# Kernel tuning notes

Measured on AMD Instinct MI355X. Metric: run time of the kernel, lower is better.

## Reference

```python
import numpy as np
import jax
import jax.numpy as jnp
from jax import lax


D_MODEL = 1024
BATCH = 2
SEQ = 16384
DEPTH = 2
DEC_BATCH = 32
DEC_SEQ = 2048

HEAD_DIM = 64
ATTN_SCALE = HEAD_DIM ** -0.5
A_HEADS = D_MODEL // 2 // HEAD_DIM
A_WIDTH = A_HEADS * HEAD_DIM
A_BRANCHES = ((128, 1), (512, 4), (2048, 16))
A_BLOCK = 128
B_GROUPS = 4
B_WINDOWS = (2, 4, 8, 16)
B_WIDTH = D_MODEL // 2
B_GROUP_DIM = B_WIDTH // B_GROUPS
EVEN_IN = 3 * A_WIDTH + B_WIDTH
EVEN_MIX = A_WIDTH + B_WIDTH
C_HEADS = D_MODEL // HEAD_DIM
C_WIDTH = C_HEADS * HEAD_DIM
GRID_W = 64
NA_ROWS = 8
NA_COLS = 16
T5_BUCKETS = 32
T5_MAX_DIST = 1024
D_FF = -(-8 * D_MODEL // (3 * 256)) * 256
N_EVEN = (DEPTH + 1) // 2
N_ODD = DEPTH // 2
NEG = -1e30
EPS = 1e-6


def rms_norm(x, g):
    xf = x.astype(jnp.float32)
    y = xf * lax.rsqrt(jnp.mean(xf * xf, axis=-1, keepdims=True) + EPS)
    return (y * g.astype(jnp.float32)).astype(x.dtype)


def modulate(h, shift, scale):
    return h * (1 + scale[:, None, :]) + shift[:, None, :]


def t5_bucket(rel):
    nb = T5_BUCKETS // 2
    max_exact = nb // 2
    ret = (rel > 0).astype(np.int32) * nb
    n = np.abs(rel)
    large = max_exact + (np.log(np.maximum(n, 1) / max_exact) / np.log(T5_MAX_DIST / max_exact)
                         * (nb - max_exact)).astype(np.int32)
    large = np.minimum(large, nb - 1)
    return (ret + np.where(n < max_exact, n, large)).astype(np.int32)


def dilated_branch(q, k, v, t5_table, window, dilation):
    b, L, h, dh = q.shape
    r = (window // 2) // dilation
    Ls = L // dilation

    def to_sub(t):
        return t.reshape(b, Ls, dilation, h, dh).transpose(0, 2, 1, 3, 4).reshape(b * dilation, Ls, h, dh)

    qs, ks, vs = to_sub(q), to_sub(k), to_sub(v)
    bq = min(A_BLOCK, Ls)
    nb = -(-Ls // bq)
    Lp = nb * bq
    kw = bq + 2 * r
    qs = jnp.pad(qs, ((0, 0), (0, Lp - Ls), (0, 0), (0, 0)))
    pad_k = ((0, 0), (r, Lp - Ls + r), (0, 0), (0, 0))
    ks = jnp.pad(ks, pad_k)
    vs = jnp.pad(vs, pad_k)
    idx = np.arange(nb)[:, None] * bq + np.arange(kw)[None, :]
    kb = ks[:, idx]
    vb = vs[:, idx]
    qb = qs.reshape(-1, nb, bq, h, dh)
    rel = np.arange(kw)[None, :] - r - np.arange(bq)[:, None]
    kpos = idx - r
    valid = (np.abs(rel) <= r)[None] & ((kpos >= 0) & (kpos < Ls))[:, None, :]
    bias = jnp.transpose(t5_table[t5_bucket(rel * dilation)], (2, 0, 1)).astype(jnp.float32)
    s = jnp.einsum('nbqhd,nbkhd->nbhqk', qb, kb, preferred_element_type=jnp.float32) * ATTN_SCALE + bias
    s = jnp.where(valid[None, :, None], s, NEG)
    m = jnp.max(s, axis=-1)
    p = jnp.exp(s - m[..., None])
    den = jnp.sum(p, axis=-1)
    o = jnp.einsum('nbhqk,nbkhd->nbqhd', p.astype(vb.dtype), vb, preferred_element_type=jnp.float32)
    o = o / jnp.transpose(den, (0, 1, 3, 2))[..., None]
    lse = jnp.transpose(m + jnp.log(den), (0, 1, 3, 2))
    o = o.reshape(b, dilation, Lp, h, dh)[:, :, :Ls].transpose(0, 2, 1, 3, 4).reshape(b, L, h, dh)
    lse = lse.reshape(b, dilation, Lp, h)[:, :, :Ls].transpose(0, 2, 1, 3).reshape(b, L, h)
    return o, lse


def multiscale_pool(u, w_grp, scale):
    b, L, _ = u.shape
    ug = u.reshape(b, L, B_GROUPS, B_GROUP_DIM)
    t = np.arange(L)
    outs = []
    for g, w in enumerate(B_WINDOWS):
        ch = ug[:, :, g].astype(jnp.float32)
        cs = jnp.concatenate([jnp.zeros((b, 1, B_GROUP_DIM), jnp.float32), jnp.cumsum(ch, axis=1)], axis=1)
        lo = np.clip(t - w // 2, 0, L)
        hi = np.clip(t + w // 2, 0, L)
        cnt = (hi - lo).astype(np.float32)
        mean = (cs[:, hi] - cs[:, lo]) / cnt[None, :, None]
        outs.append(mean - ch)
    pooled = jnp.stack(outs, axis=2)
    y = jnp.einsum('blgc,gcd->blgd', pooled, w_grp.astype(jnp.float32))
    y = y * scale.astype(jnp.float32).reshape(B_GROUPS, B_GROUP_DIM)
    return y.reshape(b, L, B_WIDTH).astype(u.dtype)


def even_mixer(h, w_in, w_out, pool_w, pool_scale, t5_table):
    b, L, _ = h.shape
    z = h @ w_in
    q, k, v, u = jnp.split(z, [A_WIDTH, 2 * A_WIDTH, 3 * A_WIDTH], axis=-1)
    q = q.reshape(b, L, A_HEADS, HEAD_DIM)
    k = k.reshape(b, L, A_HEADS, HEAD_DIM)
    v = v.reshape(b, L, A_HEADS, HEAD_DIM)
    outs, lses = [], []
    for window, dilation in A_BRANCHES:
        o, l = dilated_branch(q, k, v, t5_table, window, dilation)
        outs.append(o)
        lses.append(l)
    wts = jax.nn.softmax(jnp.stack(lses, axis=0), axis=0)
    ya = jnp.sum(wts[..., None] * jnp.stack(outs, axis=0), axis=0)
    ya = ya.reshape(b, L, A_WIDTH).astype(h.dtype)
    yb = multiscale_pool(u, pool_w, pool_scale)
    return jnp.concatenate([ya, yb], axis=-1) @ w_out


def neighbourhood_attn(q, k, v, rpb):
    b, L, h, dh = q.shape
    rows = L // GRID_W
    kh = min(NA_ROWS, rows)
    kw = NA_COLS
    qg = q.reshape(b, rows, GRID_W, h, dh)
    kg = k.reshape(b, rows, GRID_W, h, dh)
    vg = v.reshape(b, rows, GRID_W, h, dh)
    c = np.arange(GRID_W)
    cstart = np.clip(c - kw // 2, 0, GRID_W - kw)
    colmask = (c[None, :] >= cstart[:, None]) & (c[None, :] < cstart[:, None] + kw)
    coloff = np.clip(c[None, :] - c[:, None] + NA_COLS - 1, 0, 2 * NA_COLS - 2)

    def row_block(r):
        rs = jnp.clip(r - kh // 2, 0, rows - kh)
        qr = lax.dynamic_index_in_dim(qg, r, axis=1, keepdims=False)
        kr = lax.dynamic_slice_in_dim(kg, rs, kh, axis=1)
        vr = lax.dynamic_slice_in_dim(vg, rs, kh, axis=1)
        rowoff = rs + jnp.arange(kh) - r + (NA_ROWS - 1)
        bias = jnp.take(rpb, rowoff, axis=1)[:, :, coloff]
        bias = jnp.transpose(bias, (0, 2, 1, 3)).astype(jnp.float32)
        s = jnp.einsum('bqhd,bikhd->bhqik', qr, kr, preferred_element_type=jnp.float32) * ATTN_SCALE + bias
        s = jnp.where(colmask[:, None, :], s, NEG)
        p = jax.nn.softmax(s.reshape(b, h, GRID_W, kh * GRID_W), axis=-1)
        return jnp.einsum('bhqn,bnhd->bqhd', p.astype(vr.dtype), vr.reshape(b, kh * GRID_W, h, dh))

    out = lax.map(row_block, jnp.arange(rows))
    return jnp.transpose(out, (1, 0, 2, 3, 4)).reshape(b, L, h * dh)


def odd_mixer(h, w_qkv, w_out, rpb):
    b, L, _ = h.shape
    q, k, v = jnp.split(h @ w_qkv, 3, axis=-1)
    q = q.reshape(b, L, C_HEADS, HEAD_DIM)
    k = k.reshape(b, L, C_HEADS, HEAD_DIM)
    v = v.reshape(b, L, C_HEADS, HEAD_DIM)
    return neighbourhood_attn(q, k, v, rpb).astype(h.dtype) @ w_out


def swiglu(h, w_gate, w_up, w_down):
    return (jax.nn.silu(h @ w_gate) * (h @ w_up)) @ w_down


def setup_inputs(seed: int = 0) -> dict:
    key = jax.random.key(seed)
    ks = jax.random.split(key, 20)
    f32 = jnp.float32

    def nrm(k, shape, s):
        return jax.random.normal(k, shape, f32) * s

    return {
        'x_prompt': nrm(ks[0], (BATCH, SEQ, D_MODEL), 1.0),
        'x_sample': nrm(ks[1], (DEC_BATCH, DEC_SEQ, D_MODEL), 1.0),
        'c_prompt': nrm(ks[2], (BATCH, D_MODEL), 1.0),
        'c_sample': nrm(ks[3], (DEC_BATCH, D_MODEL), 1.0),
        'norm_g': 1.0 + nrm(ks[4], (DEPTH, 4, D_MODEL), 0.05),
        'ada_w': nrm(ks[5], (DEPTH, D_MODEL, 6 * D_MODEL), 0.5 * D_MODEL ** -0.5),
        'ada_b': nrm(ks[6], (DEPTH, 6 * D_MODEL), 0.02),
        'ffn_w_gate': nrm(ks[7], (DEPTH, D_MODEL, D_FF), D_MODEL ** -0.5),
        'ffn_w_up': nrm(ks[8], (DEPTH, D_MODEL, D_FF), D_MODEL ** -0.5),
        'ffn_w_down': nrm(ks[9], (DEPTH, D_FF, D_MODEL), D_FF ** -0.5),
        'even_w_in': nrm(ks[10], (N_EVEN, D_MODEL, EVEN_IN), D_MODEL ** -0.5),
        'even_w_out': nrm(ks[11], (N_EVEN, EVEN_MIX, D_MODEL), EVEN_MIX ** -0.5),
        'pool_w': nrm(ks[12], (N_EVEN, B_GROUPS, B_GROUP_DIM, B_GROUP_DIM), B_GROUP_DIM ** -0.5),
        'pool_scale': 1.0 + nrm(ks[13], (N_EVEN, B_WIDTH), 0.1),
        't5_table': nrm(ks[14], (T5_BUCKETS, A_HEADS), 0.5),
        'odd_w_qkv': nrm(ks[15], (N_ODD, D_MODEL, 3 * C_WIDTH), D_MODEL ** -0.5),
        'odd_w_out': nrm(ks[16], (N_ODD, C_WIDTH, D_MODEL), C_WIDTH ** -0.5),
        'odd_rpb': nrm(ks[17], (N_ODD, C_HEADS, 2 * NA_ROWS - 1, 2 * NA_COLS - 1), 0.5),
    }


def reference(x_prompt, x_sample, c_prompt, c_sample, norm_g, ada_w, ada_b, ffn_w_gate, ffn_w_up,
              ffn_w_down, even_w_in, even_w_out, pool_w, pool_scale, t5_table, odd_w_qkv, odd_w_out, odd_rpb):
    def trunk(x, c):
        for layer in range(DEPTH):
            mod = jax.nn.silu(c) @ ada_w[layer] + ada_b[layer]
            sh1, sc1, g1, sh2, sc2, g2 = jnp.split(mod, 6, axis=-1)
            g = norm_g[layer]
            h = modulate(rms_norm(x, g[0]), sh1, sc1)
            i = layer // 2
            if layer % 2 == 0:
                y = even_mixer(h, even_w_in[i], even_w_out[i], pool_w[i], pool_scale[i], t5_table)
            else:
                y = odd_mixer(h, odd_w_qkv[i], odd_w_out[i], odd_rpb[i])
            x = x + g1[:, None, :] * rms_norm(y, g[1])
            h = modulate(rms_norm(x, g[2]), sh2, sc2)
            y = swiglu(h, ffn_w_gate[layer], ffn_w_up[layer], ffn_w_down[layer])
            x = x + g2[:, None, :] * rms_norm(y, g[3])
        return x

    y_prompt = trunk(x_prompt, c_prompt)
    y_sample = trunk(x_sample, c_sample)
    return (y_prompt, y_sample)
```

## Files before the change

### kernel.hip

```cpp
#include <hip/hip_runtime.h>
#include <hip/hip_cooperative_groups.h>
#include <cstdio>
#include <cstdint>
namespace cg = cooperative_groups;

#ifndef MK_COOP
#define MK_COOP 1
#endif

#define LAS __attribute__((address_space(3)))
typedef unsigned short bf16_t;
typedef short bf16x8 __attribute__((ext_vector_type(8)));
typedef short s16x4 __attribute__((ext_vector_type(4)));
typedef float f32x4 __attribute__((ext_vector_type(4)));
typedef float f32x16 __attribute__((ext_vector_type(16)));
typedef unsigned u32x4 __attribute__((ext_vector_type(4)));
typedef unsigned u32x2 __attribute__((ext_vector_type(2)));

namespace pg8 {
constexpr int BM = 256, BK = 64, HALF = 128, HTB = HALF * BK * 2, STAGE_BYTES = 8 * HTB, NXCD = 8, WGM = 8;
__host__ __device__ __forceinline__ int lds_byte(int r, int c) { const int st = (r >> 4) * 2 + (c >> 5), rr = r & 15, cc = c & 31, ob = rr * 64 + cc * 2; return st * 1024 + (ob ^ (((ob >> 9) & 1) << 5)); }
__host__ __device__ __forceinline__ void stage_rc(int b, int& R, int& C) { const int st = b / 1024, sb = b % 1024, swz = sb ^ (((sb >> 9) & 1) << 5); R = (st >> 1) * 16 + swz / 64; C = (st & 1) * 32 + (swz % 64) / 2; }
__host__ __device__ __forceinline__ int perm32(int rho) { const int n = rho >> 4, i = rho & 15; return 8 * (i >> 2) + 4 * n + (i & 3); }

struct Unit { int pm, pn; };
struct Gemm { const bf16_t* A; const bf16_t* Bt; int M, N, K; };

struct StaticOrder {
    int nM, nN, nwg, G, c;
    __host__ __device__ void init(int M, int N, int G_, int c_) { nM = M / BM; nN = N / BM; nwg = nM * nN; G = G_; c = c_; }
    __host__ __device__ bool next(int i, Unit& u) const {
        const long L = (long)i * G + c; if (L >= nwg) return false;
        int wgid = (int)L; { const int q = nwg / NXCD, r = nwg % NXCD, xcd = wgid % NXCD, off = wgid / NXCD; wgid = (xcd < r ? xcd * (q + 1) : r * (q + 1) + (xcd - r) * q) + off; }
        const int nig = WGM * nN, gid = wgid / nig, fm = gid * WGM, gsz = (nM - fm) < WGM ? (nM - fm) : WGM;
        u.pm = fm + ((wgid % nig) % gsz); u.pn = (wgid % nig) / gsz; return true;
    }
    __device__ __forceinline__ void a_ready(const Unit&) const {}
    __device__ __forceinline__ void done(const Unit&) const {}
};

__device__ __forceinline__ unsigned cvt_pk_bf16(float lo, float hi) { unsigned r; asm volatile("v_cvt_pk_bf16_f32 %0, %1, %2" : "=v"(r) : "v"(lo), "v"(hi)); return r; }

struct EpiBf16 {
    static constexpr bool PERM = true, AFTER_DRAIN = false;
    bf16_t* O; int ldc;
    __device__ __forceinline__ void operator()(const f32x4 (&acc)[2][2][4][2], const Unit& u, int wr, int wc, int fr, int fq) const {
        const int row0 = u.pm * BM + wr * 64 + fr; const int col0 = u.pn * BM + wc * 32 + 8 * fq;
#pragma unroll
        for (int ai = 0; ai < 2; ++ai)
#pragma unroll
            for (int m = 0; m < 4; ++m) { bf16_t* rowp = O + (size_t)(row0 + ai * HALF + m * 16) * ldc + col0;
#pragma unroll
                for (int bj = 0; bj < 2; ++bj) { const f32x4 v0 = acc[ai][bj][m][0], v1 = acc[ai][bj][m][1];
                    u32x4 w; w.x = cvt_pk_bf16(v0[0], v0[1]); w.y = cvt_pk_bf16(v0[2], v0[3]); w.z = cvt_pk_bf16(v1[0], v1[1]); w.w = cvt_pk_bf16(v1[2], v1[3]);
                    *(u32x4*)(rowp + bj * HALF) = w; } }
    }
};
struct EpiSwiglu {
    static constexpr bool PERM = true, AFTER_DRAIN = false;
    bf16_t* O; int ldc;
// ... 259 lines not shown
            const int nch = it & 15, cch = it >> 4, g = cch >> 4, c0 = (cch & 15) * 8, n = nch * 64 + lane;
            float acc[8];
#pragma unroll
            for (int j = 0; j < 8; ++j) acc[j] = 0.f;
            for (int d = 0; d < 128; ++d) {
                const float w = wo[(size_t)(512 + 128 * g + d) * D + n] * psc[128 * g + d];
#pragma unroll
                for (int j = 0; j < 8; ++j) acc[j] += pw[((size_t)g * 128 + c0 + j) * 128 + d] * w;
            }
            u32x4 o; o.x = pk2(acc[0], acc[1]); o.y = pk2(acc[2], acc[3]); o.z = pk2(acc[4], acc[5]); o.w = pk2(acc[6], acc[7]);
            *(u32x4*)(WT + (size_t)n * D + 512 + 128 * g + c0) = o;
        }
    }
}

template <bool HAS_Y, bool WRITE_X, bool WRITE_H>
__device__ __forceinline__ void norm_pass(const float* xa, const float* xb, const bf16_t* Y, const float* gate, const float* gny,
                                          float* xout, bf16_t* H, const float* sh, const float* sc, const float* gnh, int lane, int wave) {
    const int gw = blockIdx.x * NWAVES + wave, NGW = gridDim.x * NWAVES;
    for (int m = gw; m < T; m += NGW) {
        const int b = batch_of(m);
        const float* xrow = (m < TP) ? xa + (size_t)m * D : xb + (size_t)(m - TP) * D;
        f32x4 x[4];
#pragma unroll
        for (int j = 0; j < 4; ++j) x[j] = *(const f32x4*)(xrow + 4 * lane + 256 * j);
        if constexpr (HAS_Y) {
            f32x4 y[4]; float ss = 0.f;
#pragma unroll
            for (int j = 0; j < 4; ++j) { const u32x2 w = *(const u32x2*)(Y + (size_t)m * D + 4 * lane + 256 * j);
                y[j] = (f32x4){bf_lo(w.x), bf_hi(w.x), bf_lo(w.y), bf_hi(w.y)}; ss += (y[j][0] * y[j][0] + y[j][1] * y[j][1]) + (y[j][2] * y[j][2] + y[j][3] * y[j][3]); }
            const float rstd = 1.0f / sqrtf(wave_sum(ss) * (1.0f / D) + EPS);
#pragma unroll
            for (int j = 0; j < 4; ++j) { const f32x4 gt = *(const f32x4*)(gate + (size_t)b * 6144 + 4 * lane + 256 * j); const f32x4 gn = *(const f32x4*)(gny + 4 * lane + 256 * j);
                x[j] = x[j] + gt * (y[j] * rstd * gn); }
        }
        if constexpr (WRITE_X) {
#pragma unroll
            for (int j = 0; j < 4; ++j) *(f32x4*)(xout + (size_t)m * D + 4 * lane + 256 * j) = x[j];
        }
        if constexpr (WRITE_H) {
            float ss = 0.f;
#pragma unroll
            for (int j = 0; j < 4; ++j) ss += (x[j][0] * x[j][0] + x[j][1] * x[j][1]) + (x[j][2] * x[j][2] + x[j][3] * x[j][3]);
            const float rstd = 1.0f / sqrtf(wave_sum(ss) * (1.0f / D) + EPS);
#pragma unroll
            for (int j = 0; j < 4; ++j) { const int col = 4 * lane + 256 * j;
                const f32x4 gn = *(const f32x4*)(gnh + col), s1 = *(const f32x4*)(sc + (size_t)b * 6144 + col), s0 = *(const f32x4*)(sh + (size_t)b * 6144 + col);
                const f32x4 h = (x[j] * rstd * gn) * (1.0f + s1) + s0;
                u32x2 w; w.x = pk2(h[0], h[1]); w.y = pk2(h[2], h[3]); *(u32x2*)(H + (size_t)m * D + col) = w; }
        }
    }
}

template <class F>
__device__ __forceinline__ void attn_wave(const bf16_t* Z, int pitch, int qcol, int kcol, int vcol, int nblk, const F& f,
                                          LAS unsigned char* vt, int lane, bf16_t* O, int opitch, int ocol, float* lse_out, int lse_stride) {
    const int q = lane & 31, hi = lane >> 5;
    const int qtok = f.qtok(q);
    bf16x8 qf[4];
    { const bf16_t* qp = Z + (size_t)qtok * pitch + qcol + 8 * hi;
#pragma unroll
      for (int ks = 0; ks < 4; ++ks) qf[ks] = *(const bf16x8*)(qp + 16 * ks); }
    f32x16 o0, o1;
#pragma unroll
    for (int r = 0; r < 16; ++r) { o0[r] = 0.f; o1[r] = 0.f; }
    float m = NEGF, l = 0.f;
    const unsigned tr_addr = (unsigned)(size_t)vt + (unsigned)((4 * hi + ((lane & 15) >> 2)) * 192 + 32 * ((lane >> 4) & 1) + 8 * (lane & 3));
    for (int kb = 0; kb < nblk; ++kb) {
        bf16x8 kf[4];
        { const bf16_t* kp = Z + (size_t)f.ktok(kb, q) * pitch + kcol + 8 * hi;
#pragma unroll
          for (int ks = 0; ks < 4; ++ks) kf[ks] = *(const bf16x8*)(kp + 16 * ks); }
        u32x4 vv[4];
#pragma unroll
        for (int i = 0; i < 4; ++i) { const int row = (lane >> 3) + 8 * i; vv[i] = *(const u32x4*)(Z + (size_t)f.ktok(kb, row) * pitch + vcol + 8 * (lane & 7)); }
#pragma unroll
        for (int i = 0; i < 4; ++i) { const int row = (lane >> 3) + 8 * i; *(LAS u32x4*)(vt + row * 192 + 16 * (lane & 7)) = vv[i]; }
        f32x16 s;
#pragma unroll
        for (int r = 0; r < 16; ++r) s[r] = 0.f;
#pragma unroll
        for (int ks = 0; ks < 4; ++ks) s = __builtin_amdgcn_mfma_f32_32x32x16_bf16(kf[ks], qf[ks], s, 0, 0, 0);
        float mb = NEGF;
#pragma unroll
        for (int r = 0; r < 16; ++r) { const int key = (r & 3) + 8 * (r >> 2) + 4 * hi; s[r] = f.score(kb, key, q, s[r]); mb = fmaxf(mb, s[r]); }
        mb = fmaxf(mb, __shfl_xor(mb, 32));
        const float mn = fmaxf(m, mb);
        const float alpha = __expf(m - mn);
        float ps = 0.f;
#pragma unroll
        for (int r = 0; r < 16; ++r) { const float p = (s[r] > -1e29f) ? __expf(s[r] - mn) : 0.f; s[r] = p; ps += p; }
        ps += __shfl_xor(ps, 32);
        l = l * alpha + ps; m = mn;
#pragma unroll
        for (int r = 0; r < 16; ++r) { o0[r] *= alpha; o1[r] *= alpha; }
        bf16x8 pf[2];
#pragma unroll
        for (int j = 0; j < 2; ++j) { u32x4 w; w.x = pk2(s[8 * j], s[8 * j + 1]); w.y = pk2(s[8 * j + 2], s[8 * j + 3]); w.z = pk2(s[8 * j + 4], s[8 * j + 5]); w.w = pk2(s[8 * j + 6], s[8 * j + 7]);
            pf[j] = __builtin_bit_cast(bf16x8, w); }
        s16x4 a00, a01, a10, a11, b00, b01, b10, b11;
        asm volatile("s_waitcnt lgkmcnt(0)\n\t"
                     "ds_read_b64_tr_b16 %0, %8 offset:0\n\t"
                     "ds_read_b64_tr_b16 %1, %8 offset:1536\n\t"
                     "ds_read_b64_tr_b16 %2, %8 offset:3072\n\t"
                     "ds_read_b64_tr_b16 %3, %8 offset:4608\n\t"
                     "ds_read_b64_tr_b16 %4, %8 offset:64\n\t"
                     "ds_read_b64_tr_b16 %5, %8 offset:1600\n\t"
                     "ds_read_b64_tr_b16 %6, %8 offset:3136\n\t"
                     "ds_read_b64_tr_b16 %7, %8 offset:4672\n\t"
                     "s_waitcnt lgkmcnt(0)"
                     : "=&v"(a00), "=&v"(a01), "=&v"(a10), "=&v"(a11), "=&v"(b00), "=&v"(b01), "=&v"(b10), "=&v"(b11) : "v"(tr_addr) : "memory");
        const bf16x8 va0 = __builtin_shufflevector(a00, a01, 0, 1, 2, 3, 4, 5, 6, 7), va1 = __builtin_shufflevector(a10, a11, 0, 1, 2, 3, 4, 5, 6, 7);
        const bf16x8 vb0 = __builtin_shufflevector(b00, b01, 0, 1, 2, 3, 4, 5, 6, 7), vb1 = __builtin_shufflevector(b10, b11, 0, 1, 2, 3, 4, 5, 6, 7);
        o0 = __builtin_amdgcn_mfma_f32_32x32x16_bf16(va0, pf[0], o0, 0, 0, 0);
        o0 = __builtin_amdgcn_mfma_f32_32x32x16_bf16(va1, pf[1], o0, 0, 0, 0);
        o1 = __builtin_amdgcn_mfma_f32_32x32x16_bf16(vb0, pf[0], o1, 0, 0, 0);
        o1 = __builtin_amdgcn_mfma_f32_32x32x16_bf16(vb1, pf[1], o1, 0, 0, 0);
    }
    const float inv = 1.0f / l;
    bf16_t* op = O + (size_t)qtok * opitch + ocol + 4 * hi;
#pragma unroll
    for (int g4 = 0; g4 < 4; ++g4) {
        u32x2 w0; w0.x = pk2(o0[4 * g4] * inv, o0[4 * g4 + 1] * inv); w0.y = pk2(o0[4 * g4 + 2] * inv, o0[4 * g4 + 3] * inv);
        u32x2 w1; w1.x = pk2(o1[4 * g4] * inv, o1[4 * g4 + 1] * inv); w1.y = pk2(o1[4 * g4 + 2] * inv, o1[4 * g4 + 3] * inv);
        *(u32x2*)(op + 8 * g4) = w0; *(u32x2*)(op + 32 + 8 * g4) = w1;
    }
    if (lse_out != nullptr && hi == 0) lse_out[(size_t)qtok * lse_stride] = m + __logf(l);
}

struct DilF {
    int seq0, Ls, dsh, rho, s0; const LAS float* lut;
    __device__ __forceinline__ int qtok(int q) const { return seq0 + ((s0 + q) << dsh) + rho; }
    __device__ __forceinline__ int ktok(int kb, int k) const { int sk = s0 - 64 + 32 * kb + k; sk = sk < 0 ? 0 : (sk > Ls - 1 ? Ls - 1 : sk); return seq0 + (sk << dsh) + rho; }
    __device__ __forceinline__ float score(int kb, int key, int q, float s) const {
        const int rel = -64 + 32 * kb + key - q, sk = s0 + q + rel; const bool valid = (rel >= -64) && (rel <= 64) && (sk >= 0) && (sk < Ls);
        int idx = rel + 64; idx = idx < 0 ? 0 : (idx > 128 ? 128 : idx);
        return valid ? s * 0.125f + lut[idx] : NEGF; }
};
struct NaF {
    int seq0, r, rs, qh; const LAS float* rpb;
    __device__ __forceinline__ int qtok(int q) const { return seq0 + r * 64 + 32 * qh + q; }
    __device__ __forceinline__ int ktok(int kb, int k) const { return seq0 + (rs + (kb >> 1)) * 64 + 32 * (kb & 1) + k; }
    __device__ __forceinline__ float score(int kb, int key, int q, float s) const {
        const int kc = 32 * (kb & 1) + key, qc = 32 * qh + q; int cs = qc - 8; cs = cs < 0 ? 0 : (cs > 48 ? 48 : cs);
        const bool valid = (kc >= cs) && (kc < cs + 16); const int rowoff = rs + (kb >> 1) - r + 7; int co = kc - qc + 15; co = co < 0 ? 0 : (co > 30 ? 30 : co);
        return valid ? s * 0.125f + rpb[rowoff * 31 + co] : NEGF; }
};

__device__ __forceinline__ void seq_of(int tok0, int& seq0, int& L) { if (tok0 < TP) { seq0 = tok0 & ~(LP - 1); L = LP; } else { seq0 = TP + ((tok0 - TP) & ~(LSM - 1)); L = LSM; } }

__device__ __forceinline__ void dilated_phase(const Args& a, LAS unsigned char* lds, int tid, int lane, int wave) {
    LAS float* lut = (LAS float*)(lds + 49152);
    for (int i = tid; i < 3 * 8 * 129; i += NTHR) { const int br = i / 1032, rem = i % 1032, h = rem / 129, j = rem % 129; lut[i] = a.in[14][T5B[br][j] * 8 + h]; }
    __syncthreads();
    LAS unsigned char* vt = lds + wave * 6144;
    const bf16_t* Z = (const bf16_t*)(a.ws + WS_Z);
    const int gw = blockIdx.x * NWAVES + wave, NGW = gridDim.x * NWAVES;
    constexpr int NT = (T / 512) * 8 * 3 * 16;
    for (int task = gw; task < NT; task += NGW) {
        const int i = task & 15; int rest = task >> 4; const int br = rest % 3; rest /= 3; const int h = rest & 7, chunk = rest >> 3;
        int seq0, L; seq_of(chunk * 512, seq0, L);
        const int off = chunk * 512 - seq0, dsh = 2 * br;
        DilF f; f.seq0 = seq0; f.Ls = L >> dsh; f.dsh = dsh; f.rho = i >> (4 - dsh); f.s0 = (off >> dsh) + 32 * (i & ((16 >> dsh) - 1)); f.lut = lut + (br * 8 + h) * 129;
        bf16_t* O = (bf16_t*)(a.ws + (br < 2 ? WS_OB01 + (size_t)br * T * 512 * 2 : WS_OB2));
        float* lse = (float*)(a.ws + WS_LSE) + (size_t)br * T * 8 + h;
        attn_wave(Z, EVEN_IN, h * 64, 512 + h * 64, 1024 + h * 64, 5, f, vt, lane, O, 512, h * 64, lse, 8);
    }
}

__device__ __forceinline__ void combine_pool_phase(const Args& a, int lane, int wave) {
    const bf16_t* Z = (const bf16_t*)(a.ws + WS_Z);
    const bf16_t* OB0 = (const bf16_t*)(a.ws + WS_OB01); const bf16_t* OB1 = OB0 + (size_t)T * 512; const bf16_t* OB2 = (const bf16_t*)(a.ws + WS_OB2);
    const float* LSE = (const float*)(a.ws + WS_LSE);
    bf16_t* MX = (bf16_t*)(a.ws + WS_MX);
    const int gw = blockIdx.x * NWAVES + wave, NGW = gridDim.x * NWAVES;
    for (int t = gw; t < T; t += NGW) {
        const int h = lane >> 3;
        const float l0 = LSE[(size_t)t * 8 + h], l1 = LSE[((size_t)T + t) * 8 + h], l2 = LSE[((size_t)2 * T + t) * 8 + h];
        const float mx = fmaxf(l0, fmaxf(l1, l2));
        float w0 = __expf(l0 - mx), w1 = __expf(l1 - mx), w2 = __expf(l2 - mx);
        const float inv = 1.0f / (w0 + w1 + w2); w0 *= inv; w1 *= inv; w2 *= inv;
        const u32x4 a0 = *(const u32x4*)(OB0 + (size_t)t * 512 + 8 * lane), a1 = *(const u32x4*)(OB1 + (size_t)t * 512 + 8 * lane), a2 = *(const u32x4*)(OB2 + (size_t)t * 512 + 8 * lane);
        u32x4 o;
#pragma unroll
        for (int j = 0; j < 4; ++j) { const float lo = w0 * bf_lo(a0[j]) + w1 * bf_lo(a1[j]) + w2 * bf_lo(a2[j]); const float hi = w0 * bf_hi(a0[j]) + w1 * bf_hi(a1[j]) + w2 * bf_hi(a2[j]); o[j] = pk2(lo, hi); }
        *(u32x4*)(MX + (size_t)t * D + 8 * lane) = o;
        int seq0, L; seq_of(t, seq0, L);
        const int tl = t - seq0, half = 1 << (lane >> 4);
        const int lo_t = (tl - half) < 0 ? 0 : (tl - half), hi_t = (tl + half) > L ? L : (tl + half);
        float sum[8];
#pragma unroll
        for (int j = 0; j < 8; ++j) sum[j] = 0.f;
        for (int tt = lo_t; tt < hi_t; ++tt) { const u32x4 u = *(const u32x4*)(Z + (size_t)(seq0 + tt) * EVEN_IN + 1536 + 8 * lane);
#pragma unroll
            for (int j = 0; j < 4; ++j) { sum[2 * j] += bf_lo(u[j]); sum[2 * j + 1] += bf_hi(u[j]); } }
        const float rc = 1.0f / (float)(hi_t - lo_t);
        const u32x4 uc = *(const u32x4*)(Z + (size_t)t * EVEN_IN + 1536 + 8 * lane);
        u32x4 p;
#pragma unroll
        for (int j = 0; j < 4; ++j) p[j] = pk2(sum[2 * j] * rc - bf_lo(uc[j]), sum[2 * j + 1] * rc - bf_hi(uc[j]));
        *(u32x4*)(MX + (size_t)t * D + 512 + 8 * lane) = p;
    }
}

__device__ __forceinline__ void na_phase(const Args& a, LAS unsigned char* lds, int tid, int lane, int wave) {
    LAS float* rpb = (LAS float*)(lds + 49152);
    for (int i = tid; i < 16 * 15 * 31; i += NTHR) rpb[i] = a.in[17][i];
    __syncthreads();
    LAS unsigned char* vt = lds + wave * 6144;
    const bf16_t* Z = (const bf16_t*)(a.ws + WS_Z);
    bf16_t* MX = (bf16_t*)(a.ws + WS_MX);
    const int gw = blockIdx.x * NWAVES + wave, NGW = gridDim.x * NWAVES;
    constexpr int NT = (T / 32) * 16;
    for (int task = gw; task < NT; task += NGW) {
        const int h = task & 15, tok0 = (task >> 4) * 32;
        int seq0, L; seq_of(tok0, seq0, L);
        const int off = tok0 - seq0, rows = L >> 6, r = off >> 6;
        int rs = r - 4; rs = rs < 0 ? 0 : (rs > rows - 8 ? rows - 8 : rs);
        NaF f; f.seq0 = seq0; f.r = r; f.rs = rs; f.qh = (off >> 5) & 1; f.rpb = rpb + h * 465;
        attn_wave(Z, QKV, h * 64, 1024 + h * 64, 2048 + h * 64, 16, f, vt, lane, MX, D, h * 64, nullptr, 0);
    }
}

constexpr int NPHASE = 17;
__global__ void __launch_bounds__(NTHR, 2) mega_fwd(Args a) {
    extern __shared__ __attribute__((aligned(16))) unsigned char lds_raw[];
    LAS unsigned char* lds = (LAS unsigned char*)lds_raw;
    const int tid = threadIdx.x, lane = tid & 63, wave = __builtin_amdgcn_readfirstlane(tid >> 6);
    const int G = gridDim.x;
    unsigned char* ws = a.ws;
    float* mod = (float*)(ws + WS_MOD);
    const float* ng = a.in[4];
    bf16_t* H = (bf16_t*)(ws + WS_H); bf16_t* Zb = (bf16_t*)(ws + WS_Z); bf16_t* MX = (bf16_t*)(ws + WS_MX);
    float* out = a.out;
    const int lo = a.ph_lo, hi = a.ph_hi;
#define IN(k) (lo <= (k) && (k) < hi)
#define SEAM(k) do { if (IN(k) && IN((k) + 1)) { cg::this_grid().sync(); } } while (0)
#define MODV(layer, sel) (mod + (size_t)(layer) * NBATCH * 6144 + (sel) * 1024)
#define NGV(layer, sel) (ng + ((layer) * 4 + (sel)) * 1024)
#define GEMM(Ap, Btp, N_, K_, EPI) do { pg8::Gemm g{Ap, Btp, T, N_, K_}; pg8::StaticOrder S; S.init(T, N_, G, (int)blockIdx.x); \
        pg8::gemm_phase<decltype(EPI), pg8::StaticOrder, true, true>(lds, g, S, EPI); } while (0)

    if (IN(0)) { p0_prologue(a, lds, tid, lane, wave); } SEAM(0);
    if (IN(1)) { norm_pass<false, false, true>(a.in[0], a.in[1], nullptr, nullptr, nullptr, nullptr, H, MODV(0, 0), MODV(0, 1), NGV(0, 0), lane, wave); } SEAM(1);
    if (IN(2)) { pg8::EpiBf16 E{Zb, EVEN_IN}; GEMM(H, (const bf16_t*)(ws + WS_WIN), EVEN_IN, D, E); } SEAM(2);
    if (IN(3)) { dilated_phase(a, lds, tid, lane, wave); } SEAM(3);
    if (IN(4)) { combine_pool_phase(a, lane, wave); } SEAM(4);
    if (IN(5)) { pg8::EpiBf16 E{H, D}; GEMM(MX, (const bf16_t*)(ws + WS_WOUT0), D, D, E); } SEAM(5);
    if (IN(6)) { norm_pass<true, true, true>(a.in[0], a.in[1], H, MODV(0, 2), NGV(0, 1), out, H, MODV(0, 3), MODV(0, 4), NGV(0, 2), lane, wave); } SEAM(6);
    if (IN(7)) { pg8::EpiSwiglu E{Zb, DFF}; GEMM(H, (const bf16_t*)(ws + WS_WGU), NGU, D, E); } SEAM(7);
    if (IN(8)) { pg8::EpiBf16 E{H, D}; GEMM(Zb, (const bf16_t*)(ws + WS_WD), D, DFF, E); } SEAM(8);
    if (IN(9)) { norm_pass<true, true, true>(out, out + (size_t)TP * D, H, MODV(0, 5), NGV(0, 3), out, H, MODV(1, 0), MODV(1, 1), NGV(1, 0), lane, wave); } SEAM(9);
    if (IN(10)) { pg8::EpiBf16 E{Zb, QKV}; GEMM(H, (const bf16_t*)(ws + WS_WQKV), QKV, D, E); } SEAM(10);
    if (IN(11)) { na_phase(a, lds, tid, lane, wave); } SEAM(11);
    if (IN(12)) { pg8::EpiBf16 E{H, D}; GEMM(MX, (const bf16_t*)(ws + WS_WOUT1), D, D, E); } SEAM(12);
    if (IN(13)) { norm_pass<true, true, true>(out, out + (size_t)TP * D, H, MODV(1, 2), NGV(1, 1), out, H, MODV(1, 3), MODV(1, 4), NGV(1, 2), lane, wave); } SEAM(13);
    if (IN(14)) { pg8::EpiSwiglu E{Zb, DFF}; GEMM(H, (const bf16_t*)(ws + WS_WGU) + (size_t)NGU * D, NGU, D, E); } SEAM(14);
    if (IN(15)) { pg8::EpiBf16 E{H, D}; GEMM(Zb, (const bf16_t*)(ws + WS_WD) + (size_t)D * DFF, D, DFF, E); } SEAM(15);
    if (IN(16)) { norm_pass<true, true, false>(out, out + (size_t)TP * D, H, MODV(1, 5), NGV(1, 3), out, nullptr, nullptr, nullptr, nullptr, lane, wave); }
#undef IN
#undef SEAM
}

extern "C" void kernel_launch(void* const* d_in, const int* in_sizes, int n_in, void* d_out, int out_size, void* d_ws, size_t ws_size, hipStream_t stream) {
    static int grid = 0;
    if (grid == 0) {
        if (n_in != 18 || out_size != T * D || ws_size < WS_END) { fprintf(stderr, "kernel_launch: unexpected shapes: n_in %d out %d ws %zu (need %zu)\n", n_in, out_size, ws_size, (size_t)WS_END); grid = -1; return; }
        int dev = 0, cus = 0, per_cu = 0;
        if (hipGetDevice(&dev) != hipSuccess || hipDeviceGetAttribute(&cus, hipDeviceAttributeMultiprocessorCount, dev) != hipSuccess) { grid = -1; return; }
        if (hipFuncSetAttribute((const void*)mega_fwd, hipFuncAttributeMaxDynamicSharedMemorySize, LDS_BYTES) != hipSuccess) { fprintf(stderr, "kernel_launch: hipFuncSetAttribute failed\n"); grid = -1; return; }
        if (hipOccupancyMaxActiveBlocksPerMultiprocessor(&per_cu, (const void*)mega_fwd, NTHR, LDS_BYTES) != hipSuccess || per_cu < 1) { fprintf(stderr, "kernel_launch: occupancy query says %d\n", per_cu); per_cu = 1; }
        (void)hipGetLastError();
        grid = cus * per_cu;
    }
    if (grid < 0) return;
    Args a{};
    for (int i = 0; i < 18; ++i) a.in[i] = (const float*)d_in[i];
    a.out = (float*)d_out; a.ws = (unsigned char*)d_ws;
#if MK_COOP
    a.ph_lo = 0; a.ph_hi = NPHASE;
    void* args[] = {&a};
    hipError_t e = hipLaunchCooperativeKernel((const void*)mega_fwd, dim3(grid), dim3(NTHR), args, LDS_BYTES, stream);
    if (e != hipSuccess) fprintf(stderr, "cooperative launch failed: %s (grid %d)\n", hipGetErrorString(e), grid);
#else
    for (int p = 0; p < NPHASE; ++p) { a.ph_lo = p; a.ph_hi = p + 1; hipLaunchKernelGGL(mega_fwd, dim3(grid), dim3(NTHR), LDS_BYTES, stream, a); }
#endif
}
```

Measured before the change: 7.600 ms.

## Streamline windowed attention: exp2 softmax, lazy rescale, KV prefetch, tighter NA blocks

Rewrites the attention inner loop used by the dilated and neighborhood phases. The log2e factor is folded into the query scale and bias tables so the loop can use exp2. The running max is only rescaled when it grows by more than a threshold, and masking work is skipped for interior blocks. K/V loads for the next block are prefetched into registers. The neighborhood phase is re-tiled from 16 key blocks to 12 with 16-column groups, and tasks are mapped per XCD by head. It also adds a PROBE_REP macro that can repeat phases for timing; it defaults to off. The risks are extra register pressure from the prefetch and added complexity in the masking paths.

```diff
diff --git a/kernel.hip b/kernel.hip
--- a/kernel.hip
+++ b/kernel.hip
@@ -6,6 +6,9 @@
 
 #ifndef MK_COOP
 #define MK_COOP 1
+#endif
+#ifndef PROBE_REP
+#define PROBE_REP 0
 #endif
 
 #define LAS __attribute__((address_space(3)))
@@ -371,8 +374,10 @@
     }
 }
 
-template <class F>
-__device__ __forceinline__ void attn_wave(const bf16_t* Z, int pitch, int qcol, int kcol, int vcol, int nblk, const F& f,
+constexpr float LOG2E = 1.4426950408889634f, LN2 = 0.6931471805599453f;
+constexpr float QSCALE = 0.125f * LOG2E;
+template <int NBLK, int UF, class F>
+__device__ __forceinline__ void attn_wave(const bf16_t* Z, int pitch, int qcol, int kcol, int vcol, const F& f,
                                           LAS unsigned char* vt, int lane, bf16_t* O, int opitch, int ocol, float* lse_out, int lse_stride) {
     const int q = lane & 31, hi = lane >> 5;
     const int qtok = f.qtok(q);
@@ -385,14 +390,15 @@
     for (int r = 0; r < 16; ++r) { o0[r] = 0.f; o1[r] = 0.f; }
     float m = NEGF, l = 0.f;
     const unsigned tr_addr = (unsigned)(size_t)vt + (unsigned)((4 * hi + ((lane & 15) >> 2)) * 192 + 32 * ((lane >> 4) & 1) + 8 * (lane & 3));
-    for (int kb = 0; kb < nblk; ++kb) {
-        bf16x8 kf[4];
-        { const bf16_t* kp = Z + (size_t)f.ktok(kb, q) * pitch + kcol + 8 * hi;
-#pragma unroll
-          for (int ks = 0; ks < 4; ++ks) kf[ks] = *(const bf16x8*)(kp + 16 * ks); }
-        u32x4 vv[4];
-#pragma unroll
-        for (int i = 0; i < 4; ++i) { const int row = (lane >> 3) + 8 * i; vv[i] = *(const u32x4*)(Z + (size_t)f.ktok(kb, row) * pitch + vcol + 8 * (lane & 7)); }
+    bf16x8 kf[4]; u32x4 vv[4];
+#define ATT_LOADKV(KB, KF, VV) do { const bf16_t* kp_ = Z + (size_t)f.ktok((KB), q) * pitch + kcol + 8 * hi; \
+        _Pragma("unroll") for (int ks = 0; ks < 4; ++ks) KF[ks] = *(const bf16x8*)(kp_ + 16 * ks); \
+        _Pragma("unroll") for (int i = 0; i < 4; ++i) { const int row_ = (lane >> 3) + 8 * i; VV[i] = *(const u32x4*)(Z + (size_t)f.ktok((KB), row_) * pitch + vcol + 8 * (lane & 7)); } } while (0)
+    ATT_LOADKV(0, kf, vv);
+#pragma unroll UF
+    for (int kb = 0; kb < NBLK; ++kb) {
+        bf16x8 kn[4]; u32x4 vn[4];
+        if (kb + 1 < NBLK) ATT_LOADKV(kb + 1, kn, vn);
 #pragma unroll
         for (int i = 0; i < 4; ++i) { const int row = (lane >> 3) + 8 * i; *(LAS u32x4*)(vt + row * 192 + 16 * (lane & 7)) = vv[i]; }
         f32x16 s;
@@ -400,19 +406,27 @@
         for (int r = 0; r < 16; ++r) s[r] = 0.f;
 #pragma unroll
         for (int ks = 0; ks < 4; ++ks) s = __builtin_amdgcn_mfma_f32_32x32x16_bf16(kf[ks], qf[ks], s, 0, 0, 0);
-        float mb = NEGF;
-#pragma unroll
-        for (int r = 0; r < 16; ++r) { const int key = (r & 3) + 8 * (r >> 2) + 4 * hi; s[r] = f.score(kb, key, q, s[r]); mb = fmaxf(mb, s[r]); }
+        const bool masked = f.scores(kb, s, q, hi);
+        float mb = s[0];
+#pragma unroll
+        for (int r = 1; r < 16; ++r) mb = fmaxf(mb, s[r]);
         mb = fmaxf(mb, __shfl_xor(mb, 32));
-        const float mn = fmaxf(m, mb);
-        const float alpha = __expf(m - mn);
+        if (__any(mb > m + 8.0f)) {
+            const float mn = fmaxf(m, mb); const float alpha = __builtin_amdgcn_exp2f(m - mn);
+            l *= alpha; m = mn;
+#pragma unroll
+            for (int r = 0; r < 16; ++r) { o0[r] *= alpha; o1[r] *= alpha; }
+        }
         float ps = 0.f;
-#pragma unroll
-        for (int r = 0; r < 16; ++r) { const float p = (s[r] > -1e29f) ? __expf(s[r] - mn) : 0.f; s[r] = p; ps += p; }
+        if (masked) {
+#pragma unroll
+            for (int r = 0; r < 16; ++r) { const float e = __builtin_amdgcn_exp2f(s[r] - m); const float p = (s[r] > -1e29f) ? e : 0.f; s[r] = p; ps += p; }
+        } else {
+#pragma unroll
+            for (int r = 0; r < 16; ++r) { const float p = __builtin_amdgcn_exp2f(s[r] - m); s[r] = p; ps += p; }
+        }
         ps += __shfl_xor(ps, 32);
-        l = l * alpha + ps; m = mn;
-#pragma unroll
-        for (int r = 0; r < 16; ++r) { o0[r] *= alpha; o1[r] *= alpha; }
+        l += ps;
         bf16x8 pf[2];
 #pragma unroll
         for (int j = 0; j < 2; ++j) { u32x4 w; w.x = pk2(s[8 * j], s[8 * j + 1]); w.y = pk2(s[8 * j + 2], s[8 * j + 3]); w.z = pk2(s[8 * j + 4], s[8 * j + 5]); w.w = pk2(s[8 * j + 6], s[8 * j + 7]);
@@ -435,7 +449,12 @@
         o0 = __builtin_amdgcn_mfma_f32_32x32x16_bf16(va1, pf[1], o0, 0, 0, 0);
         o1 = __builtin_amdgcn_mfma_f32_32x32x16_bf16(vb0, pf[0], o1, 0, 0, 0);
         o1 = __builtin_amdgcn_mfma_f32_32x32x16_bf16(vb1, pf[1], o1, 0, 0, 0);
-    }
+        if (kb + 1 < NBLK) {
+#pragma unroll
+            for (int i = 0; i < 4; ++i) { kf[i] = kn[i]; vv[i] = vn[i]; }
+        }
+    }
+#undef ATT_LOADKV
     const float inv = 1.0f / l;
     bf16_t* op = O + (size_t)qtok * opitch + ocol + 4 * hi;
 #pragma unroll
@@ -444,46 +463,73 @@
         u32x2 w1; w1.x = pk2(o1[4 * g4] * inv, o1[4 * g4 + 1] * inv); w1.y = pk2(o1[4 * g4 + 2] * inv, o1[4 * g4 + 3] * inv);
         *(u32x2*)(op + 8 * g4) = w0; *(u32x2*)(op + 32 + 8 * g4) = w1;
     }
-    if (lse_out != nullptr && hi == 0) lse_out[(size_t)qtok * lse_stride] = m + __logf(l);
+    if (lse_out != nullptr && hi == 0) lse_out[(size_t)qtok * lse_stride] = (m + __builtin_amdgcn_logf(l)) * LN2;
 }
 
 struct DilF {
-    int seq0, Ls, dsh, rho, s0; const LAS float* lut;
+    int seq0, Ls, dsh, rho, s0; const LAS float* lut; bool edge;
     __device__ __forceinline__ int qtok(int q) const { return seq0 + ((s0 + q) << dsh) + rho; }
     __device__ __forceinline__ int ktok(int kb, int k) const { int sk = s0 - 64 + 32 * kb + k; sk = sk < 0 ? 0 : (sk > Ls - 1 ? Ls - 1 : sk); return seq0 + (sk << dsh) + rho; }
-    __device__ __forceinline__ float score(int kb, int key, int q, float s) const {
-        const int rel = -64 + 32 * kb + key - q, sk = s0 + q + rel; const bool valid = (rel >= -64) && (rel <= 64) && (sk >= 0) && (sk < Ls);
-        int idx = rel + 64; idx = idx < 0 ? 0 : (idx > 128 ? 128 : idx);
-        return valid ? s * 0.125f + lut[idx] : NEGF; }
+    __device__ __forceinline__ bool scores(int kb, f32x16& s, int q, int hi) const {
+        const int bq = 4 * hi - q;
+        if (edge) {
+#pragma unroll
+            for (int r = 0; r < 16; ++r) { const int idx = 32 * kb + (r & 3) + 8 * (r >> 2) + bq, sk = s0 + q + idx - 64;
+                const bool valid = (idx >= 0) && (idx <= 128) && (sk >= 0) && (sk < Ls); const int ii = idx < 0 ? 0 : (idx > 128 ? 128 : idx);
+                const float bv = lut[ii]; const float t = s[r] * QSCALE + bv; s[r] = valid ? t : NEGF; }
+            return true;
+        }
+        const LAS float* lp = lut + bq + 32 * kb;
+        if (kb == 0) {
+#pragma unroll
+            for (int r = 0; r < 16; ++r) { const int c = (r & 3) + 8 * (r >> 2); const float bv = lp[c]; const float t = s[r] * QSCALE + bv; s[r] = (c + bq >= 0) ? t : NEGF; }
+            return true;
+        }
+        if (kb == 4) {
+#pragma unroll
+            for (int r = 0; r < 16; ++r) { const int c = (r & 3) + 8 * (r >> 2); const float bv = lp[c]; const float t = s[r] * QSCALE + bv; s[r] = (c + bq <= 0) ? t : NEGF; }
+            return true;
+        }
+#pragma unroll
+        for (int r = 0; r < 16; ++r) { const int c = (r & 3) + 8 * (r >> 2); s[r] = s[r] * QSCALE + lp[c]; }
+        return false;
+    }
 };
 struct NaF {
     int seq0, r, rs, qh; const LAS float* rpb;
     __device__ __forceinline__ int qtok(int q) const { return seq0 + r * 64 + 32 * qh + q; }
-    __device__ __forceinline__ int ktok(int kb, int k) const { return seq0 + (rs + (kb >> 1)) * 64 + 32 * (kb & 1) + k; }
-    __device__ __forceinline__ float score(int kb, int key, int q, float s) const {
-        const int kc = 32 * (kb & 1) + key, qc = 32 * qh + q; int cs = qc - 8; cs = cs < 0 ? 0 : (cs > 48 ? 48 : cs);
-        const bool valid = (kc >= cs) && (kc < cs + 16); const int rowoff = rs + (kb >> 1) - r + 7; int co = kc - qc + 15; co = co < 0 ? 0 : (co > 30 ? 30 : co);
-        return valid ? s * 0.125f + rpb[rowoff * 31 + co] : NEGF; }
+    __device__ __forceinline__ int ktok(int kb, int k) const { const int rp = kb / 3, cg = qh + kb % 3; return seq0 + (rs + 2 * rp + (k >> 4)) * 64 + 16 * cg + (k & 15); }
+    __device__ __forceinline__ bool scores(int kb, f32x16& s, int q, int hi) const {
+        const int rp = kb / 3, cg = qh + kb % 3, qc = 32 * qh + q; int cs = qc - 8; cs = cs < 0 ? 0 : (cs > 48 ? 48 : cs);
+        const int dm = 16 * cg - cs + 4 * hi;
+        const LAS float* lp = rpb + (rs + 2 * rp - r + 7) * 31 + 16 * cg - qc + 15 + 4 * hi;
+#pragma unroll
+        for (int r16 = 0; r16 < 16; ++r16) { const int i2 = r16 >> 3, cr = (r16 & 3) + 8 * ((r16 >> 2) & 1);
+            const float bv = lp[i2 * 31 + cr]; const float t = s[r16] * QSCALE + bv; s[r16] = ((unsigned)(dm + cr) < 16u) ? t : NEGF; }
+        return true;
+    }
 };
 
 __device__ __forceinline__ void seq_of(int tok0, int& seq0, int& L) { if (tok0 < TP) { seq0 = tok0 & ~(LP - 1); L = LP; } else { seq0 = TP + ((tok0 - TP) & ~(LSM - 1)); L = LSM; } }
 
 __device__ __forceinline__ void dilated_phase(const Args& a, LAS unsigned char* lds, int tid, int lane, int wave) {
     LAS float* lut = (LAS float*)(lds + 49152);
-    for (int i = tid; i < 3 * 8 * 129; i += NTHR) { const int br = i / 1032, rem = i % 1032, h = rem / 129, j = rem % 129; lut[i] = a.in[14][T5B[br][j] * 8 + h]; }
+    for (int i = tid; i < 3 * 8 * 129; i += NTHR) { const int br = i / 1032, rem = i % 1032, h = rem / 129, j = rem % 129; lut[i] = a.in[14][T5B[br][j] * 8 + h] * LOG2E; }
     __syncthreads();
     LAS unsigned char* vt = lds + wave * 6144;
     const bf16_t* Z = (const bf16_t*)(a.ws + WS_Z);
-    const int gw = blockIdx.x * NWAVES + wave, NGW = gridDim.x * NWAVES;
-    constexpr int NT = (T / 512) * 8 * 3 * 16;
-    for (int task = gw; task < NT; task += NGW) {
-        const int i = task & 15; int rest = task >> 4; const int br = rest % 3; rest /= 3; const int h = rest & 7, chunk = rest >> 3;
+    const int G8 = gridDim.x >> 3, lw = (blockIdx.x >> 3) * NWAVES + wave, NLW = G8 * NWAVES, xh = blockIdx.x & 7;
+    constexpr int NTX = (T / 512) * 3 * 16;
+    if ((int)blockIdx.x >= G8 * 8) return;
+    for (int j = lw; j < NTX; j += NLW) {
+        const int i = j & 15; int rest = j >> 4; const int br = rest % 3; const int chunk = rest / 3; const int h = xh;
         int seq0, L; seq_of(chunk * 512, seq0, L);
         const int off = chunk * 512 - seq0, dsh = 2 * br;
         DilF f; f.seq0 = seq0; f.Ls = L >> dsh; f.dsh = dsh; f.rho = i >> (4 - dsh); f.s0 = (off >> dsh) + 32 * (i & ((16 >> dsh) - 1)); f.lut = lut + (br * 8 + h) * 129;
+        f.edge = (f.s0 < 64) || (f.s0 + 96 > f.Ls);
         bf16_t* O = (bf16_t*)(a.ws + (br < 2 ? WS_OB01 + (size_t)br * T * 512 * 2 : WS_OB2));
         float* lse = (float*)(a.ws + WS_LSE) + (size_t)br * T * 8 + h;
-        attn_wave(Z, EVEN_IN, h * 64, 512 + h * 64, 1024 + h * 64, 5, f, vt, lane, O, 512, h * 64, lse, 8);
+        attn_wave<5, 5>(Z, EVEN_IN, h * 64, 512 + h * 64, 1024 + h * 64, f, vt, lane, O, 512, h * 64, lse, 8);
     }
 }
 
@@ -524,20 +570,21 @@
 
 __device__ __forceinline__ void na_phase(const Args& a, LAS unsigned char* lds, int tid, int lane, int wave) {
     LAS float* rpb = (LAS float*)(lds + 49152);
-    for (int i = tid; i < 16 * 15 * 31; i += NTHR) rpb[i] = a.in[17][i];
+    for (int i = tid; i < 16 * 15 * 31; i += NTHR) rpb[i] = a.in[17][i] * LOG2E;
     __syncthreads();
     LAS unsigned char* vt = lds + wave * 6144;
     const bf16_t* Z = (const bf16_t*)(a.ws + WS_Z);
     bf16_t* MX = (bf16_t*)(a.ws + WS_MX);
-    const int gw = blockIdx.x * NWAVES + wave, NGW = gridDim.x * NWAVES;
-    constexpr int NT = (T / 32) * 16;
-    for (int task = gw; task < NT; task += NGW) {
-        const int h = task & 15, tok0 = (task >> 4) * 32;
+    const int G8 = gridDim.x >> 3, lw = (blockIdx.x >> 3) * NWAVES + wave, NLW = G8 * NWAVES, xh = blockIdx.x & 7;
+    constexpr int NTX = (T / 32) * 2;
+    if ((int)blockIdx.x >= G8 * 8) return;
+    for (int j = lw; j < NTX; j += NLW) {
+        const int h = 2 * xh + (j & 1), tok0 = (j >> 1) * 32;
         int seq0, L; seq_of(tok0, seq0, L);
         const int off = tok0 - seq0, rows = L >> 6, r = off >> 6;
         int rs = r - 4; rs = rs < 0 ? 0 : (rs > rows - 8 ? rows - 8 : rs);
         NaF f; f.seq0 = seq0; f.r = r; f.rs = rs; f.qh = (off >> 5) & 1; f.rpb = rpb + h * 465;
-        attn_wave(Z, QKV, h * 64, 1024 + h * 64, 2048 + h * 64, 16, f, vt, lane, MX, D, h * 64, nullptr, 0);
+        attn_wave<12, 1>(Z, QKV, h * 64, 1024 + h * 64, 2048 + h * 64, f, vt, lane, MX, D, h * 64, nullptr, 0);
     }
 }
 
@@ -560,23 +607,23 @@
 #define GEMM(Ap, Btp, N_, K_, EPI) do { pg8::Gemm g{Ap, Btp, T, N_, K_}; pg8::StaticOrder S; S.init(T, N_, G, (int)blockIdx.x); \
         pg8::gemm_phase<decltype(EPI), pg8::StaticOrder, true, true>(lds, g, S, EPI); } while (0)
 
-    if (IN(0)) { p0_prologue(a, lds, tid, lane, wave); } SEAM(0);
-    if (IN(1)) { norm_pass<false, false, true>(a.in[0], a.in[1], nullptr, nullptr, nullptr, nullptr, H, MODV(0, 0), MODV(0, 1), NGV(0, 0), lane, wave); } SEAM(1);
-    if (IN(2)) { pg8::EpiBf16 E{Zb, EVEN_IN}; GEMM(H, (const bf16_t*)(ws + WS_WIN), EVEN_IN, D, E); } SEAM(2);
-    if (IN(3)) { dilated_phase(a, lds, tid, lane, wave); } SEAM(3);
-    if (IN(4)) { combine_pool_phase(a, lane, wave); } SEAM(4);
-    if (IN(5)) { pg8::EpiBf16 E{H, D}; GEMM(MX, (const bf16_t*)(ws + WS_WOUT0), D, D, E); } SEAM(5);
-    if (IN(6)) { norm_pass<true, true, true>(a.in[0], a.in[1], H, MODV(0, 2), NGV(0, 1), out, H, MODV(0, 3), MODV(0, 4), NGV(0, 2), lane, wave); } SEAM(6);
-    if (IN(7)) { pg8::EpiSwiglu E{Zb, DFF}; GEMM(H, (const bf16_t*)(ws + WS_WGU), NGU, D, E); } SEAM(7);
-    if (IN(8)) { pg8::EpiBf16 E{H, D}; GEMM(Zb, (const bf16_t*)(ws + WS_WD), D, DFF, E); } SEAM(8);
-    if (IN(9)) { norm_pass<true, true, true>(out, out + (size_t)TP * D, H, MODV(0, 5), NGV(0, 3), out, H, MODV(1, 0), MODV(1, 1), NGV(1, 0), lane, wave); } SEAM(9);
-    if (IN(10)) { pg8::EpiBf16 E{Zb, QKV}; GEMM(H, (const bf16_t*)(ws + WS_WQKV), QKV, D, E); } SEAM(10);
-    if (IN(11)) { na_phase(a, lds, tid, lane, wave); } SEAM(11);
-    if (IN(12)) { pg8::EpiBf16 E{H, D}; GEMM(MX, (const bf16_t*)(ws + WS_WOUT1), D, D, E); } SEAM(12);
-    if (IN(13)) { norm_pass<true, true, true>(out, out + (size_t)TP * D, H, MODV(1, 2), NGV(1, 1), out, H, MODV(1, 3), MODV(1, 4), NGV(1, 2), lane, wave); } SEAM(13);
-    if (IN(14)) { pg8::EpiSwiglu E{Zb, DFF}; GEMM(H, (const bf16_t*)(ws + WS_WGU) + (size_t)NGU * D, NGU, D, E); } SEAM(14);
-    if (IN(15)) { pg8::EpiBf16 E{H, D}; GEMM(Zb, (const bf16_t*)(ws + WS_WD) + (size_t)D * DFF, D, DFF, E); } SEAM(15);
-    if (IN(16)) { norm_pass<true, true, false>(out, out + (size_t)TP * D, H, MODV(1, 5), NGV(1, 3), out, nullptr, nullptr, nullptr, nullptr, lane, wave); }
+    if (IN(0)) { p0_prologue(a, lds, tid, lane, wave); if (PROBE_REP & (1 << 0)) { __syncthreads(); p0_prologue(a, lds, tid, lane, wave); } } SEAM(0);
+    if (IN(1)) { norm_pass<false, false, true>(a.in[0], a.in[1], nullptr, nullptr, nullptr, nullptr, H, MODV(0, 0), MODV(0, 1), NGV(0, 0), lane, wave); if (PROBE_REP & (1 << 1)) { __syncthreads(); norm_pass<false, false, true>(a.in[0], a.in[1], nullptr, nullptr, nullptr, nullptr, H, MODV(0, 0), MODV(0, 1), NGV(0, 0), lane, wave); } } SEAM(1);
+    if (IN(2)) { pg8::EpiBf16 E{Zb, EVEN_IN}; GEMM(H, (const bf16_t*)(ws + WS_WIN), EVEN_IN, D, E); if (PROBE_REP & (1 << 2)) { __syncthreads(); pg8::EpiBf16 E{Zb, EVEN_IN}; GEMM(H, (const bf16_t*)(ws + WS_WIN), EVEN_IN, D, E); } } SEAM(2);
+    if (IN(3)) { dilated_phase(a, lds, tid, lane, wave); if (PROBE_REP & (1 << 3)) { __syncthreads(); dilated_phase(a, lds, tid, lane, wave); } } SEAM(3);
+    if (IN(4)) { combine_pool_phase(a, lane, wave); if (PROBE_REP & (1 << 4)) { __syncthreads(); combine_pool_phase(a, lane, wave); } } SEAM(4);
+    if (IN(5)) { pg8::EpiBf16 E{H, D}; GEMM(MX, (const bf16_t*)(ws + WS_WOUT0), D, D, E); if (PROBE_REP & (1 << 5)) { __syncthreads(); pg8::EpiBf16 E{H, D}; GEMM(MX, (const bf16_t*)(ws + WS_WOUT0), D, D, E); } } SEAM(5);
+    if (IN(6)) { norm_pass<true, true, true>(a.in[0], a.in[1], H, MODV(0, 2), NGV(0, 1), out, H, MODV(0, 3), MODV(0, 4), NGV(0, 2), lane, wave); if (PROBE_REP & (1 << 6)) { __syncthreads(); norm_pass<true, true, true>(a.in[0], a.in[1], H, MODV(0, 2), NGV(0, 1), out, H, MODV(0, 3), MODV(0, 4), NGV(0, 2), lane, wave); } } SEAM(6);
+    if (IN(7)) { pg8::EpiSwiglu E{Zb, DFF}; GEMM(H, (const bf16_t*)(ws + WS_WGU), NGU, D, E); if (PROBE_REP & (1 << 7)) { __syncthreads(); pg8::EpiSwiglu E{Zb, DFF}; GEMM(H, (const bf16_t*)(ws + WS_WGU), NGU, D, E); } } SEAM(7);
+    if (IN(8)) { pg8::EpiBf16 E{H, D}; GEMM(Zb, (const bf16_t*)(ws + WS_WD), D, DFF, E); if (PROBE_REP & (1 << 8)) { __syncthreads(); pg8::EpiBf16 E{H, D}; GEMM(Zb, (const bf16_t*)(ws + WS_WD), D, DFF, E); } } SEAM(8);
+    if (IN(9)) { norm_pass<true, true, true>(out, out + (size_t)TP * D, H, MODV(0, 5), NGV(0, 3), out, H, MODV(1, 0), MODV(1, 1), NGV(1, 0), lane, wave); if (PROBE_REP & (1 << 9)) { __syncthreads(); norm_pass<true, true, true>(out, out + (size_t)TP * D, H, MODV(0, 5), NGV(0, 3), out, H, MODV(1, 0), MODV(1, 1), NGV(1, 0), lane, wave); } } SEAM(9);
+    if (IN(10)) { pg8::EpiBf16 E{Zb, QKV}; GEMM(H, (const bf16_t*)(ws + WS_WQKV), QKV, D, E); if (PROBE_REP & (1 << 10)) { __syncthreads(); pg8::EpiBf16 E{Zb, QKV}; GEMM(H, (const bf16_t*)(ws + WS_WQKV), QKV, D, E); } } SEAM(10);
+    if (IN(11)) { na_phase(a, lds, tid, lane, wave); if (PROBE_REP & (1 << 11)) { __syncthreads(); na_phase(a, lds, tid, lane, wave); } } SEAM(11);
+    if (IN(12)) { pg8::EpiBf16 E{H, D}; GEMM(MX, (const bf16_t*)(ws + WS_WOUT1), D, D, E); if (PROBE_REP & (1 << 12)) { __syncthreads(); pg8::EpiBf16 E{H, D}; GEMM(MX, (const bf16_t*)(ws + WS_WOUT1), D, D, E); } } SEAM(12);
+    if (IN(13)) { norm_pass<true, true, true>(out, out + (size_t)TP * D, H, MODV(1, 2), NGV(1, 1), out, H, MODV(1, 3), MODV(1, 4), NGV(1, 2), lane, wave); if (PROBE_REP & (1 << 13)) { __syncthreads(); norm_pass<true, true, true>(out, out + (size_t)TP * D, H, MODV(1, 2), NGV(1, 1), out, H, MODV(1, 3), MODV(1, 4), NGV(1, 2), lane, wave); } } SEAM(13);
+    if (IN(14)) { pg8::EpiSwiglu E{Zb, DFF}; GEMM(H, (const bf16_t*)(ws + WS_WGU) + (size_t)NGU * D, NGU, D, E); if (PROBE_REP & (1 << 14)) { __syncthreads(); pg8::EpiSwiglu E{Zb, DFF}; GEMM(H, (const bf16_t*)(ws + WS_WGU) + (size_t)NGU * D, NGU, D, E); } } SEAM(14);
+    if (IN(15)) { pg8::EpiBf16 E{H, D}; GEMM(Zb, (const bf16_t*)(ws + WS_WD) + (size_t)D * DFF, D, DFF, E); if (PROBE_REP & (1 << 15)) { __syncthreads(); pg8::EpiBf16 E{H, D}; GEMM(Zb, (const bf16_t*)(ws + WS_WD) + (size_t)D * DFF, D, DFF, E); } } SEAM(15);
+    if (IN(16)) { norm_pass<true, true, false>(out, out + (size_t)TP * D, H, MODV(1, 5), NGV(1, 3), out, nullptr, nullptr, nullptr, nullptr, lane, wave); if (PROBE_REP & (1 << 16)) { __syncthreads(); norm_pass<true, true, false>(out, out + (size_t)TP * D, H, MODV(1, 5), NGV(1, 3), out, nullptr, nullptr, nullptr, nullptr, lane, wave); } }
 #undef IN
 #undef SEAM
 }
```

Result: faster. 7.151 ms (-5.9%).
